# Kernel optimization log

Measured on AMD Instinct MI355X. Metric: run time of the kernel, lower is better.

Reference implementation:

```python
import math
import jax, jax.numpy as jnp
from jax import lax

D_MODEL = 1024
BATCH = 8
SEQ = 2048
DEPTH = 4
DEC_BATCH = 128
DEC_SEQ = 8
PAST_LEN = 16384

SSD_HEAD_DIM = 64
SSD_HEADS = D_MODEL // SSD_HEAD_DIM
SSD_INNER = SSD_HEADS * SSD_HEAD_DIM
SSD_GROUPS = 2
SSD_STATE = 128
SSD_CONV = 4
SSD_CHUNK = 128
SSD_CONV_DIM = SSD_INNER + 2 * SSD_GROUPS * SSD_STATE
DT_MIN = 0.001
DT_MAX = 0.1
SGU_WIDTH = D_MODEL // 2
SGU_GROUPS = 4
SGU_CHUNK = 128
SGU_GW = SGU_WIDTH // SGU_GROUPS
POOL_WIDTH = D_MODEL // 2
POOL_WINDOWS = (2, 4, 8, 16)
POOL_GROUPS = len(POOL_WINDOWS)
POOL_GW = POOL_WIDTH // POOL_GROUPS
POOL_BUF = max(POOL_WINDOWS) - 1
D_FF = -(-8 * D_MODEL // (3 * 256)) * 256
PLE_DIM = 256
N_BRANCH = 3
EPS = 1e-6
O_Z = 0
O_XBC = O_Z + SSD_INNER
O_DT = O_XBC + SSD_CONV_DIM
O_UV = O_DT + SSD_HEADS
O_POOL = O_UV + 2 * SGU_WIDTH
O_GATE = O_POOL + POOL_WIDTH
IN_DIM = O_GATE + N_BRANCH * D_MODEL


def rmsnorm(x, g):
    xf = x.astype(jnp.float32)
    y = xf * lax.rsqrt(jnp.mean(xf * xf, axis=-1, keepdims=True) + EPS)
    return (y * g.astype(jnp.float32)).astype(x.dtype)


def segsum(a):
    cs = jnp.cumsum(a, axis=-1)
    diff = cs[..., :, None] - cs[..., None, :]
    T = a.shape[-1]
    mask = jnp.tril(jnp.ones((T, T), dtype=bool))
    return jnp.where(mask, diff, -jnp.inf)


def ssd_scan(xdt, da, b, c, h0):
    n, L, H, P = xdt.shape
    G, N = b.shape[2], b.shape[3]
    R = H // G
    Q = min(SSD_CHUNK, L)
    Lp = -(-L // Q) * Q
    pad = Lp - L
    if pad:
        pw = ((0, 0), (0, pad), (0, 0), (0, 0))
        xdt = jnp.pad(xdt, pw)
        b = jnp.pad(b, pw)
        c = jnp.pad(c, pw)
        da = jnp.pad(da, ((0, 0), (0, pad), (0, 0)))
    nc = Lp // Q
    X = xdt.reshape(n, nc, Q, G, R, P)
    A = da.reshape(n, nc, Q, G, R).transpose(0, 3, 4, 1, 2)
    Bc = b.reshape(n, nc, Q, G, N)
    Cc = c.reshape(n, nc, Q, G, N)
    A_cs = jnp.cumsum(A, axis=-1)
    Lmat = jnp.exp(segsum(A))
    CB = jnp.einsum('bclgn,bcsgn->bgcls', Cc, Bc)
    y_diag = jnp.einsum('bgrcls,bcsgrp->bclgrp', CB[:, :, None] * Lmat, X)
    decay_states = jnp.exp(A_cs[..., -1:] - A_cs)
    states = jnp.einsum('bclgn,bgrcl,bclgrp->bcgrpn', Bc, decay_states, X)
    states = jnp.concatenate([h0.reshape(n, 1, G, R, P, N), states], axis=1)
    chunk_tot = jnp.pad(A_cs[..., -1], ((0, 0), (0, 0), (0, 0), (1, 0)))
    decay_chunk = jnp.exp(segsum(chunk_tot))
    new_states = jnp.einsum('bgrzc,bcgrpn->bzgrpn', decay_chunk, states)
    prev_states, final = new_states[:, :-1], new_states[:, -1]
    y_off = jnp.einsum('bclgn,bcgrpn,bgrcl->bclgrp', Cc, prev_states, jnp.exp(A_cs))
    y = (y_diag + y_off).reshape(n, Lp, H, P)[:, :L]
    return y, final.reshape(n, H, P, N)


def ssd_branch(z, xbc, dt_raw, conv_buf, h0, conv_w, conv_b, dt_bias, a_log, d_skip, norm_g):
    n, L, _ = xbc.shape
    dtype = xbc.dtype
    f32 = jnp.float32
    xp = jnp.concatenate([conv_buf.astype(dtype), xbc], axis=1)
    new_conv = xp[:, -(SSD_CONV - 1):]
    acc = xp[:, 0:L] * conv_w[0]
    for k in range(1, SSD_CONV):
        acc = acc + xp[:, k:k + L] * conv_w[k]
    xbc_c = jax.nn.silu((acc + conv_b).astype(f32))
    xs = xbc_c[..., :SSD_INNER].reshape(n, L, SSD_HEADS, SSD_HEAD_DIM)
    bs = xbc_c[..., SSD_INNER:SSD_INNER + SSD_GROUPS * SSD_STATE].reshape(n, L, SSD_GROUPS, SSD_STATE)
    cs = xbc_c[..., SSD_INNER + SSD_GROUPS * SSD_STATE:].reshape(n, L, SSD_GROUPS, SSD_STATE)
    dt = jax.nn.softplus(dt_raw.astype(f32) + dt_bias.astype(f32))
    a = -jnp.exp(a_log.astype(f32))
    y, h_last = ssd_scan(xs * dt[..., None], dt * a, bs, cs, h0.astype(f32))
    y = y + d_skip.astype(f32)[:, None] * xs
    y = y.reshape(n, L, SSD_INNER) * jax.nn.silu(z.astype(f32))
    yg = y.reshape(n, L, SSD_GROUPS, SSD_INNER // SSD_GROUPS)
    yg = yg * lax.rsqrt(jnp.mean(yg * yg, axis=-1, keepdims=True) + EPS)
    y = yg.reshape(n, L, SSD_INNER) * norm_g.astype(f32)
    return y.astype(dtype), new_conv, h_last.astype(h0.dtype)


def sgu_branch(uv, ln_g, ln_b, w_sp, b_sp):
    n, L, _ = uv.shape
    dtype = uv.dtype
    f32 = jnp.float32
    a = jax.nn.gelu(uv.astype(f32))
    u, v = a[..., :SGU_WIDTH], a[..., SGU_WIDTH:]
    mu = jnp.mean(v, axis=-1, keepdims=True)
    var = jnp.mean(jnp.square(v - mu), axis=-1, keepdims=True)
    vn = (v - mu) * lax.rsqrt(var + EPS) * ln_g.astype(f32) + ln_b.astype(f32)
    Lp = -(-L // SGU_CHUNK) * SGU_CHUNK
    vp = jnp.pad(vn, ((0, 0), (0, Lp - L), (0, 0)))
    vc = vp.reshape(n, Lp // SGU_CHUNK, SGU_CHUNK, SGU_GROUPS, SGU_GW)
    wm = w_sp.astype(f32) * jnp.tril(jnp.ones((SGU_CHUNK, SGU_CHUNK), f32))
    s = jnp.einsum('gts,bcsgd->bctgd', wm, vc) + b_sp.astype(f32).T[None, None, :, :, None]
    s = s.reshape(n, Lp, SGU_WIDTH)[:, :L]
    return (u * s).astype(dtype), vn.astype(dtype)


def pool_branch(xc, buf, start, pool_w, pool_scale):
    n, L, C = xc.shape
    f32 = jnp.float32
    xf = xc.astype(f32)
    xp = jnp.concatenate([buf.astype(f32), xf], axis=1)
    new_buf = xp[:, -POOL_BUF:].astype(xc.dtype)
    cs = jnp.concatenate([jnp.zeros((n, 1, C), f32), jnp.cumsum(xp, axis=1)], axis=1)
    pos = start + jnp.arange(L)
    means = []
    for g, w in enumerate(POOL_WINDOWS):
        sl = slice(g * POOL_GW, (g + 1) * POOL_GW)
        hi = cs[:, POOL_BUF + 1:POOL_BUF + 1 + L, sl]
        lo = cs[:, POOL_BUF + 1 - w:POOL_BUF + 1 - w + L, sl]
        cnt = jnp.minimum(pos + 1, w).astype(f32)
        means.append((hi - lo) / cnt[None, :, None])
    pooled = jnp.concatenate(means, axis=-1)
    d = (pooled - xf).reshape(n, L, POOL_GROUPS, POOL_GW)
    y = jnp.einsum('blgc,gcd->blgd', d, pool_w.astype(f32)).reshape(n, L, C) * pool_scale.astype(f32)
    return y.astype(xc.dtype), new_buf


def trunk(x, p, conv_state, ssm_state, pool_state, start, W):
    (norm_mix, w_in, conv_w, conv_b, dt_bias, a_log, d_skip, ssd_norm, sgu_ln_g, sgu_ln_b,
     w_spatial, b_spatial, pool_w, pool_scale, w_br_a, w_br_b, w_br_c, w_out, norm_ffn,
     w_gate_up, w_down, norm_ple, w_ple_gate, w_ple_up, final_norm) = W
    n, L, _ = x.shape
    v_from = ((start + L - 1) // SGU_CHUNK) * SGU_CHUNK - start
    convs, ssms, pools, vrows = [], [], [], []
    for i in range(DEPTH):
        h = rmsnorm(x, norm_mix[i])
        proj = h @ w_in[i]
        ya, c_new, s_new = ssd_branch(proj[..., O_Z:O_XBC], proj[..., O_XBC:O_DT], proj[..., O_DT:O_UV],
                                      conv_state[i], ssm_state[i], conv_w[i], conv_b[i], dt_bias[i],
                                      a_log[i], d_skip[i], ssd_norm[i])
        yb, v_new = sgu_branch(proj[..., O_UV:O_POOL], sgu_ln_g[i], sgu_ln_b[i], w_spatial[i], b_spatial[i])
        yc, p_new = pool_branch(proj[..., O_POOL:O_GATE], pool_state[i], start, pool_w[i], pool_scale[i])
        g = jax.nn.sigmoid(proj[..., O_GATE:].astype(jnp.float32)).astype(x.dtype)
        merged = (g[..., :D_MODEL] * (ya @ w_br_a[i])
                  + g[..., D_MODEL:2 * D_MODEL] * (yb @ w_br_b[i])
                  + g[..., 2 * D_MODEL:] * (yc @ w_br_c[i]))
        x = x + merged @ w_out[i]
        h = rmsnorm(x, norm_ffn[i])
        gu = h @ w_gate_up[i]
        x = x + (jax.nn.silu(gu[..., :D_FF]) * gu[..., D_FF:]) @ w_down[i]
        h = rmsnorm(x, norm_ple[i])
        x = x + (p[i] @ w_ple_up[i]) * jax.nn.sigmoid(h @ w_ple_gate[i])
        convs.append(c_new)
        ssms.append(s_new)
        pools.append(p_new)
        vrows.append(v_new[:, v_from:])
    y = rmsnorm(x, final_norm)
    return y, jnp.stack(convs), jnp.stack(ssms), jnp.stack(pools), jnp.stack(vrows)


def setup_inputs(seed: int = 0) -> dict:
    key = jax.random.key(seed)
    keys = list(jax.random.split(key, 32))
    f32 = jnp.float32

    def nrm(k, shape, scale):
        return jax.random.normal(k, shape, f32) * scale

    x_prompt = nrm(keys[0], (BATCH, SEQ, D_MODEL), 1.0)
    x_sample = nrm(keys[1], (DEC_BATCH, DEC_SEQ, D_MODEL), 1.0)
    state_conv = nrm(keys[2], (DEPTH, DEC_BATCH, SSD_CONV - 1, SSD_CONV_DIM), 1.0)
    state_ssm = nrm(keys[3], (DEPTH, DEC_BATCH, SSD_HEADS, SSD_HEAD_DIM, SSD_STATE), 0.3)
    state_pool = nrm(keys[4], (DEPTH, DEC_BATCH, POOL_BUF, POOL_WIDTH), 1.0)
    p_prompt = nrm(keys[5], (DEPTH, BATCH, SEQ, PLE_DIM), 1.0)
    p_sample = nrm(keys[6], (DEPTH, DEC_BATCH, DEC_SEQ, PLE_DIM), 1.0)
    norm_mix = 1.0 + nrm(keys[7], (DEPTH, D_MODEL), 0.02)
    w_in = nrm(keys[8], (DEPTH, D_MODEL, IN_DIM), D_MODEL ** -0.5)
    conv_w = nrm(keys[9], (DEPTH, SSD_CONV, SSD_CONV_DIM), SSD_CONV ** -0.5)
    conv_b = nrm(keys[10], (DEPTH, SSD_CONV_DIM), 0.02)
    dt0 = jnp.exp(jax.random.uniform(keys[11], (DEPTH, SSD_HEADS), f32, math.log(DT_MIN), math.log(DT_MAX)))
    dt_bias = dt0 + jnp.log(-jnp.expm1(-dt0))
    a_log = jnp.log(jax.random.uniform(keys[12], (DEPTH, SSD_HEADS), f32, 1.0, 16.0))
    d_skip = 1.0 + nrm(keys[13], (DEPTH, SSD_HEADS), 0.02)
    ssd_norm = 1.0 + nrm(keys[14], (DEPTH, SSD_INNER), 0.02)
    sgu_ln_g = 1.0 + nrm(keys[15], (DEPTH, SGU_WIDTH), 0.02)
    sgu_ln_b = nrm(keys[16], (DEPTH, SGU_WIDTH), 0.02)
    w_spatial = nrm(keys[17], (DEPTH, SGU_GROUPS, SGU_CHUNK, SGU_CHUNK), SGU_CHUNK ** -0.5)
# ... rest of the reference not shown
```

## Files before the change

kernel.hip:

```cpp
#include <hip/hip_runtime.h>
#include <hip/hip_cooperative_groups.h>
#include <cstdio>
namespace cg = cooperative_groups;

#define LAS __attribute__((address_space(3)))
typedef unsigned short bf16_t;
typedef unsigned char uchar;
typedef short bf16x8 __attribute__((ext_vector_type(8)));
typedef float f32x4 __attribute__((ext_vector_type(4)));
typedef unsigned u32x4 __attribute__((ext_vector_type(4)));
typedef unsigned u32x2 __attribute__((ext_vector_type(2)));

#ifndef MULTI_LAUNCH
#define MULTI_LAUNCH 0
#endif

constexpr int MT = 17408, MPR = 16384, DM = 1024, NPROJ = 7168, NIN = 7424, DFF = 2816;
constexpr float EPS = 1e-6f;
constexpr int NTHR = 512;
constexpr int LDS_BYTES = 143360;
constexpr int C_Z = 0, C_XBC = 1024, C_U = 2560, C_V = 3072, C_POOL = 3584, C_GA = 4096, C_GB = 5120, C_GC = 6144;
constexpr size_t al256(size_t x) { return (x + 255) & ~(size_t)255; }
constexpr size_t WS_WIN = 0;
constexpr size_t WS_WBR = WS_WIN + (size_t)4 * NIN * 1024 * 2;
// ... 268 lines not shown
    bf16x8 At[4][2], B0[2][2], B1[2][2];
    const char* cA = P.pa(cur); const char* cB = P.pb(cur);
    PG8_STAGE(PG8_SB(0, 0), cB, voffB); PG8_STAGE(PG8_SA(0, 0), cA, voffA); PG8_STAGE(PG8_SB(0, 1), cB + hstepB, voffB); PG8_STAGE(PG8_SA(0, 1), cA + hstepA, voffA);
    if (wr == 1) PG8_BAR;
    PG8_WAIT_V(4); PG8_BAR;
    PG8_STAGE(PG8_SB(1, 0), cB + kstep, voffB); PG8_STAGE(PG8_SA(1, 0), cA + kstep, voffA); PG8_STAGE(PG8_SB(1, 1), cB + hstepB + kstep, voffB);
    PG8_WAIT_V(6); PG8_BAR;
    for (;;) {
        const bool has_next = P.next(ui + 1, nxt);
        const char* nA = has_next ? P.pa(nxt) : cA; const char* nB = has_next ? P.pb(nxt) : cB;
        for (int t = 0; t < nt; t += 2) {
            const bool last = (t == nt - 2);
            const char* a1 = cA + (size_t)(t + 1) * kstep;
            const char* a2 = last ? nA : cA + (size_t)(t + 2) * kstep; const char* b2 = last ? nB : cB + (size_t)(t + 2) * kstep;
            const char* a3 = a2 + kstep; const char* b3 = b2 + kstep;
            PG8_LDB(B0, 0, 0); PG8_SCHED; PG8_LDA(At, 0, 0); PG8_STAGE(PG8_SA(1, 1), a1 + hstepA, voffA);
            PG8_WAIT_L(8); PG8_BAR; PG8_WAIT_L(0); PG8_MMA(0, 0, At, B0); PG8_BAR; PG8_SCHED;
            PG8_LDB(B1, 0, 1); PG8_STAGE(PG8_SB(0, 0), b2, voffB);
            PG8_BAR; PG8_WAIT_L(0); PG8_MMA(0, 1, At, B1); PG8_BAR;
            PG8_LDA(At, 0, 1); PG8_STAGE(PG8_SA(0, 0), a2, voffA);
            PG8_BAR; PG8_WAIT_L(0); PG8_MMA(1, 0, At, B0); PG8_BAR; PG8_SCHED;
            PG8_STAGE(PG8_SB(0, 1), b2 + hstepB, voffB);
            PG8_WAIT_V(6); PG8_BAR; PG8_MMA(1, 1, At, B1); PG8_BAR;
            PG8_LDB(B0, 1, 0); PG8_SCHED; PG8_LDA(At, 1, 0); PG8_STAGE(PG8_SA(0, 1), a2 + hstepA, voffA);
            PG8_WAIT_L(8); PG8_BAR; PG8_WAIT_L(0); PG8_MMA(0, 0, At, B0); PG8_BAR; PG8_SCHED;
            PG8_LDB(B1, 1, 1); PG8_STAGE(PG8_SB(1, 0), b3, voffB);
            PG8_BAR; PG8_WAIT_L(0); PG8_MMA(0, 1, At, B1); PG8_BAR;
            PG8_LDA(At, 1, 1); PG8_STAGE(PG8_SA(1, 0), a3, voffA);
            PG8_BAR; PG8_WAIT_L(0); PG8_MMA(1, 0, At, B0); PG8_BAR; PG8_SCHED;
            PG8_STAGE(PG8_SB(1, 1), b3 + hstepB, voffB);
            PG8_WAIT_V(6); PG8_BAR; PG8_MMA(1, 1, At, B1); PG8_BAR;
        }
        epilogue<EPI>(P, acc, cur, wr, wc, fr, fq);
        if (!has_next) break;
        if (EPI != EPI_P3 || cur.seg == 3) {
#pragma unroll
            for (int a = 0; a < 2; ++a)
#pragma unroll
                for (int b = 0; b < 2; ++b)
#pragma unroll
                    for (int m = 0; m < 4; ++m)
#pragma unroll
                        for (int n = 0; n < 2; ++n) acc[a][b][m][n] = (f32x4){0.f, 0.f, 0.f, 0.f};
        }
        cur = nxt; cA = nA; cB = nB; ++ui;
    }
    PG8_WAIT_V(0);
    if (wr == 0) PG8_BAR;
    PG8_BAR;
#undef PG8_SA
#undef PG8_SB
#undef PG8_STAGE
#undef PG8_LDA
#undef PG8_LDB
#undef PG8_MMA
#undef PG8_WAIT_V
#undef PG8_WAIT_L
#undef PG8_BAR
#undef PG8_SCHED
}

template <int NT, int KS>
__device__ __forceinline__ void wmma(const LAS uchar* A, const LAS uchar* B, int pitch, f32x4 (&acc)[NT], int fr, int fq) {
#pragma unroll 1
    for (int ks = 0; ks < KS; ++ks) {
        const bf16x8 a = *(const LAS bf16x8*)(A + fr * pitch + (ks * 32 + fq * 8) * 2);
#pragma unroll
        for (int ni = 0; ni < NT; ++ni) {
            const bf16x8 b = *(const LAS bf16x8*)(B + (ni * 16 + fr) * pitch + (ks * 32 + fq * 8) * 2);
            acc[ni] = __builtin_amdgcn_mfma_f32_16x16x32_bf16(b, a, acc[ni], 0, 0, 0);
        }
    }
}
constexpr int PB = 272;

__device__ __forceinline__ int map_row(int n, int map) {
    if (map == 1) return n < 2560 ? n : (n < 2576 ? 7168 + (n - 2560) : n - 16);
    if (map == 2) { const int up = n >= DFF, nn = up ? n - DFF : n; return 32 * (nn >> 4) + 16 * up + (nn & 15); }
    return n;
}
__device__ __forceinline__ void tr_tile(LAS float* T, const float* src, int N, bf16_t* dst, int ldd, int dcol0, int k0, int n0, int map, const float* gk = nullptr) {
    const int tid = TIDX;
    __syncthreads();
#pragma unroll
    for (int ps = 0; ps < 2; ++ps) { const int r = ps * 32 + (tid >> 4), c4 = (tid & 15) * 4; const int n = n0 + c4;
        f32x4 v = (f32x4){0.f, 0.f, 0.f, 0.f}; if (n < N) v = *(const f32x4*)(src + (size_t)(k0 + r) * N + n);
        if (gk) v = v * gk[k0 + r];
        T[r * 65 + c4 + 0] = v[0]; T[r * 65 + c4 + 1] = v[1]; T[r * 65 + c4 + 2] = v[2]; T[r * 65 + c4 + 3] = v[3]; }
    __syncthreads();
    { const int n = tid >> 3, k8 = (tid & 7) * 8;
        if (n0 + n < N) { u32x4 o; float f[8];
#pragma unroll
            for (int j = 0; j < 8; ++j) f[j] = T[(k8 + j) * 65 + n];
            o.x = cvt_pk_bf16(f[0], f[1]); o.y = cvt_pk_bf16(f[2], f[3]); o.z = cvt_pk_bf16(f[4], f[5]); o.w = cvt_pk_bf16(f[6], f[7]);
            *(u32x4*)(dst + (size_t)map_row(n0 + n, map) * ldd + dcol0 + k0 + k8) = o; } }
}

__device__ __forceinline__ void phase_pre(LAS uchar* lds, const Params& P) {
    const int tid = TIDX, G = GDIM, bid = BIDX;
    uchar* ws = (P.ws + launder_z());
    LAS float* T = (LAS float*)lds;
    constexpr int T_IN = 16 * 113, T_BRA = 256, T_BRB = 128, T_OUT = 256, T_GU = 16 * 88, T_DN = 44 * 16, T_PG = 256, T_PU = 64;
    constexpr int T_L = T_IN + T_BRA + T_BRB + T_OUT + T_GU + T_DN + T_PG + T_PU;
    for (int job = bid; job < 4 * T_L; job += G) {
        const int l = job / T_L; int j = job % T_L;
        if (j < T_IN) { tr_tile(T, PIN(I_WIN) + (size_t)l * 1024 * 7184, 7184, (bf16_t*)(ws + WS_WIN) + (size_t)l * NIN * 1024, 1024, 0, (j / 113) * 64, (j % 113) * 64, 1, PIN(I_NMIX) + (size_t)l * 1024); continue; } j -= T_IN;
        if (j < T_BRA) { tr_tile(T, PIN(I_WBRA) + (size_t)l * 1024 * 1024, 1024, (bf16_t*)(ws + WS_WBR) + (size_t)l * 1024 * 2048, 2048, 0, (j / 16) * 64, (j % 16) * 64, 0); continue; } j -= T_BRA;
        if (j < T_BRB) { tr_tile(T, PIN(I_WBRB) + (size_t)l * 512 * 1024, 1024, (bf16_t*)(ws + WS_WBR) + (size_t)l * 1024 * 2048, 2048, 1024, (j / 16) * 64, (j % 16) * 64, 0); continue; } j -= T_BRB;
        if (j < T_OUT) { tr_tile(T, PIN(I_WOUT) + (size_t)l * 1024 * 1024, 1024, (bf16_t*)(ws + WS_WOUT) + (size_t)l * 1024 * 1024, 1024, 0, (j / 16) * 64, (j % 16) * 64, 0); continue; } j -= T_OUT;
        if (j < T_GU) { tr_tile(T, PIN(I_WGU) + (size_t)l * 1024 * 5632, 5632, (bf16_t*)(ws + WS_WGU) + (size_t)l * 5632 * 1024, 1024, 0, (j / 88) * 64, (j % 88) * 64, 2, PIN(I_NFFN) + (size_t)l * 1024); continue; } j -= T_GU;
        if (j < T_DN) { tr_tile(T, PIN(I_WDN) + (size_t)l * DFF * 1024, 1024, (bf16_t*)(ws + WS_WDN) + (size_t)l * 1024 * DFF, DFF, 0, (j / 16) * 64, (j % 16) * 64, 0); continue; } j -= T_DN;
        if (j < T_PG) { tr_tile(T, PIN(I_WPG) + (size_t)l * 1024 * 1024, 1024, (bf16_t*)(ws + WS_WPG) + (size_t)l * 1024 * 1024, 1024, 0, (j / 16) * 64, (j % 16) * 64, 0, PIN(I_NPLE) + (size_t)l * 1024); continue; } j -= T_PG;
        tr_tile(T, PIN(I_WPU) + (size_t)l * 256 * 1024, 1024, (bf16_t*)(ws + WS_WPU) + (size_t)l * 1024 * 256, 256, 0, (j / 16) * 64, (j % 16) * 64, 0);
    }
    {
        LAS float* PW = (LAS float*)lds;
        LAS float* WC = (LAS float*)(lds + 128 * 129 * 4);
        for (int job = bid; job < 4 * 4 * 16; job += G) {
            const int l = job >> 6, g = (job >> 4) & 3, n0 = (job & 15) * 64;
            __syncthreads();
            for (int e = tid; e < 128 * 128; e += NTHR) { const int c = e >> 7, d = e & 127; PW[c * 129 + d] = PIN(I_POOLW)[((size_t)(l * 4 + g) * 128 + c) * 128 + d] * PIN(I_POOLS)[l * 512 + g * 128 + d]; }
            for (int e = tid; e < 128 * 64; e += NTHR) { const int d = e >> 6, n = e & 63; WC[d * 64 + n] = PIN(I_WBRC)[((size_t)l * 512 + g * 128 + d) * 1024 + n0 + n]; }
            __syncthreads();
            const int c = tid & 127, nq = (tid >> 7) * 16;
            float a[16];
#pragma unroll
            for (int i = 0; i < 16; ++i) a[i] = 0.f;
            for (int d = 0; d < 128; ++d) { const float pw = PW[c * 129 + d];
#pragma unroll
                for (int i = 0; i < 16; ++i) a[i] += pw * WC[d * 64 + nq + i]; }
            bf16_t* dst = (bf16_t*)(ws + WS_WBR) + (size_t)l * 1024 * 2048;
#pragma unroll
            for (int i = 0; i < 16; ++i) dst[(size_t)(n0 + nq + i) * 2048 + 1536 + g * 128 + c] = (bf16_t)(cvt_pk_bf16(a[i], 0.f) & 0xffffu);
        }
    }
    {
        const int lane = tid & 63, wv = tid >> 6;
        bf16_t* XB = (bf16_t*)(ws + WS_XN); float* RSS = (float*)(ws + WS_RSS);
        for (int row = bid * 8 + wv; row < MT; row += G * 8) {
            const float* src = row < MPR ? PIN(I_XP) + (size_t)row * 1024 : PIN(I_XS) + (size_t)(row - MPR) * 1024;
            float ss = 0.f;
#pragma unroll
            for (int i = 0; i < 4; ++i) { const int col = i * 256 + lane * 4; const f32x4 v = *(const f32x4*)(src + col);
                u32x2 o; o.x = cvt_pk_bf16(v[0], v[1]); o.y = cvt_pk_bf16(v[2], v[3]); *(u32x2*)(XB + (size_t)row * 1024 + col) = o;
                const float q0 = bf_lo(o.x), q1 = bf_hi(o.x), q2 = bf_lo(o.y), q3 = bf_hi(o.y); ss += q0 * q0 + q1 * q1 + q2 * q2 + q3 * q3; }
#pragma unroll
            for (int s = 1; s < 64; s <<= 1) ss += shx(ss, s);
            if (lane < 16) RSS[(size_t)row * 16 + lane] = lane == 0 ? ss : 0.f;
        }
    }
    {
        bf16_t* PBF = (bf16_t*)(ws + WS_PBF);
        const size_t n4 = (size_t)4 * MT * 256 / 4;
        for (size_t i = (size_t)bid * NTHR + tid; i < n4; i += (size_t)G * NTHR) {
            const size_t e = i * 4; const int l = (int)(e / ((size_t)MT * 256)); const size_t rem = e % ((size_t)MT * 256); const int row = (int)(rem >> 8), col = (int)(rem & 255);
            const float* src = row < MPR ? PIN(I_PP) + ((size_t)l * MPR + row) * 256 + col : PIN(I_PS) + ((size_t)l * 1024 + (row - MPR)) * 256 + col;
            const f32x4 v = *(const f32x4*)src; u32x2 o; o.x = cvt_pk_bf16(v[0], v[1]); o.y = cvt_pk_bf16(v[2], v[3]); *(u32x2*)(PBF + e) = o;
        }
    }
}

constexpr int L_CS = 0, L_BS = 34816, L_BDT = 69632, L_XT = 104448, L_SB = 121856, L_SC = 139264;
__device__ __forceinline__ int xbc_chan(int cc, int h, int g) { return cc < 64 ? h * 64 + cc : (cc < 192 ? 1024 + g * 128 + (cc - 64) : 1280 + g * 128 + (cc - 192)); }

__device__ __forceinline__ void ssd_prompt(LAS uchar* lds, const Params& P, int l, int b, int h) {
    const int tid = TIDX, lane = tid & 63, w = tid >> 6, fr = lane & 15, fq = lane >> 4, g = h >> 3;
    const bf16_t* PROJ = (const bf16_t*)((P.ws + launder_z()) + WS_PROJ); const float* DT = (const float*)((P.ws + launder_z()) + WS_DT);
    bf16_t* Y = (bf16_t*)((P.ws + launder_z()) + WS_Y); float* SSQ = (float*)((P.ws + launder_z()) + WS_SSQ);
    const float a_h = -__expf(PIN(I_ALOG)[l * 16 + h]), dtb = PIN(I_DTB)[l * 16 + h], Dh = PIN(I_DSKIP)[l * 16 + h];
    f32x4 S[4];
#pragma unroll
    for (int i = 0; i < 4; ++i) S[i] = (f32x4){0.f, 0.f, 0.f, 0.f};
    const int wu = __builtin_amdgcn_readfirstlane(w);
    const bf16_t* xsrc = PROJ + (size_t)(b * 2048) * NPROJ + C_XBC;
    const float* cwp = PIN(I_CONVW) + (size_t)l * 4 * 1536; const float* cbp = PIN(I_CONVB) + (size_t)l * 1536;
    const bf16_t* CBC = (const bf16_t*)((P.ws + launder_z()) + WS_CBC);
    float dN0 = 0.f, dN1 = 0.f;
#define SSD_LD1(cc, i, dst) do { if ((i) == 0) { const int ch_ = h * 64 + wu * 8; \
            _Pragma("unroll") for (int k = 0; k < 5; ++k) { const int pos = (cc) * 128 + 2 * lane - 3 + k; \
                dst[k] = (u32x4){0u, 0u, 0u, 0u}; if (pos >= 0) dst[k] = *(const u32x4*)(xsrc + (size_t)pos * NPROJ + ch_); } } \
        else { const int cgx_ = 8 * (i) + wu; const int col_ = cgx_ < 24 ? g * 128 + (cgx_ - 8) * 8 : 256 + g * 128 + (cgx_ - 24) * 8; \
            const bf16_t* cs_ = CBC + ((size_t)b * 2048 + (cc) * 128 + 2 * lane) * 512 + col_; dst[0] = *(const u32x4*)cs_; dst[1] = *(const u32x4*)(cs_ + 512); } } while (0)
#define SSD_DTLOAD(cc) do { if (w == 0) { dN0 = DT[(size_t)(b * 2048 + (cc) * 128 + 2 * lane) * 16 + h]; dN1 = DT[(size_t)(b * 2048 + (cc) * 128 + 2 * lane + 1) * 16 + h]; } } while (0)
#define SSD_SCAL(sb) do { if (w == 0) { LAS float* acs_ = (LAS float*)(lds + L_SC + (sb) * 2048); \
            const float d0 = softplusf_(dN0 + dtb), d1 = softplusf_(dN1 + dtb); const float a0 = d0 * a_h, a1 = d1 * a_h; float inc = a0 + a1; \
            _Pragma("unroll") for (int s = 1; s < 64; s <<= 1) { const float o = __shfl_up(inc, s, 64); if (lane >= s) inc += o; } \
            const float tot = __shfl(inc, 63, 64); const float c1 = inc, c0 = inc - a1; \
            acs_[2 * lane] = c0; acs_[2 * lane + 1] = c1; acs_[128 + 2 * lane] = d0; acs_[128 + 2 * lane + 1] = d1; \
            acs_[256 + 2 * lane] = __expf(c0); acs_[256 + 2 * lane + 1] = __expf(c1); acs_[384 + 2 * lane] = __expf(tot - c0) * d0; acs_[384 + 2 * lane + 1] = __expf(tot - c1) * d1; } } while (0)
#define SSD_CONV(sb, cc) do { const int lr = 2 * launder_v(lane); const LAS float* decdt_ = (const LAS float*)(lds + L_SC + (sb) * 2048) + 384; \
        u32x4 xr[2][5]; SSD_LD1(cc, 0, xr[0]); \
        _Pragma("unroll") for (int i = 0; i < 5; ++i) { const int cgx = 8 * i + wu; const int ch_ = xbc_chan(cgx * 8, h, g); \
            if (i < 4) SSD_LD1(cc, i + 1, xr[(i + 1) & 1]); \
            float xf[5][8]; \
            _Pragma("unroll") for (int k = 0; k < (i == 0 ? 5 : 2); ++k) { const u32x4 v = xr[i & 1][k]; \
                xf[k][0] = bf_lo(v.x); xf[k][1] = bf_hi(v.x); xf[k][2] = bf_lo(v.y); xf[k][3] = bf_hi(v.y); xf[k][4] = bf_lo(v.z); xf[k][5] = bf_hi(v.z); xf[k][6] = bf_lo(v.w); xf[k][7] = bf_hi(v.w); } \
// ... 12 lines not shown
            else { const int n0 = (cgx - 24) * 8; \
                u32x4 q; q.x = cvt_pk_bf16(o0[0], o0[1]); q.y = cvt_pk_bf16(o0[2], o0[3]); q.z = cvt_pk_bf16(o0[4], o0[5]); q.w = cvt_pk_bf16(o0[6], o0[7]); *(LAS u32x4*)(lds + L_CS + lr * PB + n0 * 2) = q; \
                q.x = cvt_pk_bf16(o1[0], o1[1]); q.y = cvt_pk_bf16(o1[2], o1[3]); q.z = cvt_pk_bf16(o1[4], o1[5]); q.w = cvt_pk_bf16(o1[6], o1[7]); *(LAS u32x4*)(lds + L_CS + (lr + 1) * PB + n0 * 2) = q; } } } while (0)

    __syncthreads();
    SSD_DTLOAD(0);
    SSD_SCAL(0);
    __syncthreads();
    SSD_CONV(0, 0);
#pragma unroll 1
    for (int c = 0; c < 16; ++c) {
        const int grow0 = b * 2048 + c * 128, sb = c & 1;
        LAS float* acs = (LAS float*)(lds + L_SC + sb * 2048); LAS float* dtv = acs + 128; LAS float* eacs = acs + 256;
        __syncthreads();
        if (c < 15) SSD_DTLOAD(c + 1);
        const int lrow = 16 * w + fr, row = grow0 + lrow;
        u32x2 zz[4];
#pragma unroll
        for (int ni = 0; ni < 4; ++ni) zz[ni] = *(const u32x2*)(PROJ + (size_t)row * NPROJ + C_Z + h * 64 + ni * 16 + 4 * fq);
        if (c < 15) SSD_SCAL(sb ^ 1);
        {
            f32x4 cb[8];
#pragma unroll
            for (int i = 0; i < 8; ++i) cb[i] = (f32x4){0.f, 0.f, 0.f, 0.f};
            wmma<8, 4>(lds + L_CS + w * 16 * PB, lds + L_BS, PB, cb, fr, fq);
            __syncthreads();
            const float al = acs[lrow];
#pragma unroll
            for (int ni = 0; ni < 8; ++ni) { const int s0 = ni * 16 + 4 * fq; float mv[4];
#pragma unroll
                for (int e = 0; e < 4; ++e) { const int s = s0 + e; const float dd = fminf(al - acs[s], 0.f); mv[e] = (s <= lrow) ? cb[ni][e] * __expf(dd) * dtv[s] : 0.f; }
                u32x2 o; o.x = cvt_pk_bf16(mv[0], mv[1]); o.y = cvt_pk_bf16(mv[2], mv[3]); *(LAS u32x2*)(lds + L_BS + lrow * PB + s0 * 2) = o; }
        }
        __syncthreads();
        {
            f32x4 y[4];
#pragma unroll
            for (int i = 0; i < 4; ++i) y[i] = (f32x4){0.f, 0.f, 0.f, 0.f};
            if (c > 0) { wmma<4, 4>(lds + L_CS + w * 16 * PB, lds + L_SB, PB, y, fr, fq); const float ea = eacs[lrow];
#pragma unroll
                for (int i = 0; i < 4; ++i) y[i] = y[i] * ea; }
            wmma<4, 4>(lds + L_BS + w * 16 * PB, lds + L_XT, PB, y, fr, fq);
            float ssq = 0.f;
#pragma unroll
            for (int ni = 0; ni < 4; ++ni) { const int p0 = ni * 16 + 4 * fq;
                const f32x4 ng = *(const f32x4*)(PIN(I_SSDN) + (size_t)l * 1024 + h * 64 + p0);
                float zf[4] = {bf_lo(zz[ni].x), bf_hi(zz[ni].x), bf_lo(zz[ni].y), bf_hi(zz[ni].y)}; float ov[4];
#pragma unroll
                for (int e = 0; e < 4; ++e) { const float xs = bf1(*(const LAS bf16_t*)(lds + L_XT + (p0 + e) * PB + lrow * 2)); const float v = (y[ni][e] + Dh * xs) * siluf_(zf[e]); ssq += v * v; ov[e] = v * ng[e]; }
                u32x2 o; o.x = cvt_pk_bf16(ov[0], ov[1]); o.y = cvt_pk_bf16(ov[2], ov[3]); *(u32x2*)(Y + (size_t)row * 2048 + h * 64 + p0) = o; }
            ssq += shx(ssq, 16); ssq += shx(ssq, 32);
            if (fq == 0) SSQ[(size_t)row * 16 + h] = ssq;
        }
        __syncthreads();
        {
            const float et = eacs[127];
#pragma unroll
            for (int i = 0; i < 4; ++i) S[i] = S[i] * et;
            wmma<4, 4>(lds + L_XT + (w >> 1) * 16 * PB, lds + L_BDT + (w & 1) * 64 * PB, PB, S, fr, fq);
            const int p = (w >> 1) * 16 + fr;
#pragma unroll
            for (int ni = 0; ni < 4; ++ni) { const int n0 = (w & 1) * 64 + ni * 16 + 4 * fq; u32x2 o; o.x = cvt_pk_bf16(S[ni][0], S[ni][1]); o.y = cvt_pk_bf16(S[ni][2], S[ni][3]); *(LAS u32x2*)(lds + L_SB + p * PB + n0 * 2) = o; }
        }
        __syncthreads();
        if (c < 15) SSD_CONV(sb ^ 1, c + 1);
    }
#undef SSD_LD1
#undef SSD_DTLOAD
#undef SSD_SCAL
#undef SSD_CONV
    {
        float* dst = (P.out + launder_z()) + O_SSMP + ((size_t)((l * 8 + b) * 16 + h) * 64) * 128; const int p = (w >> 1) * 16 + fr;
#pragma unroll
        for (int ni = 0; ni < 4; ++ni) { const int n0 = (w & 1) * 64 + ni * 16 + 4 * fq; *(f32x4*)(dst + (size_t)p * 128 + n0) = S[ni]; }
    }
}

__device__ __forceinline__ void ssd_sample(LAS uchar* lds, const Params& P, int l, int b, int hp) {
    const int tid = TIDX, half = tid >> 8, t8 = tid & 255, h = hp * 2 + half, g = h >> 3;
    const bf16_t* PROJ = (const bf16_t*)((P.ws + launder_z()) + WS_PROJ); const float* DT = (const float*)((P.ws + launder_z()) + WS_DT);
    bf16_t* Y = (bf16_t*)((P.ws + launder_z()) + WS_Y); float* SSQ = (float*)((P.ws + launder_z()) + WS_SSQ);
    LAS float* xs = (LAS float*)(lds + half * 16384); LAS float* Bv = xs + 512; LAS float* Cv = xs + 1536; LAS float* sdt = xs + 2560; LAS float* sdec = xs + 2568; LAS float* yv = xs + 2576;
    const int row0 = MPR + b * 8;
    __syncthreads();
    for (int cc = t8; cc < 320; cc += 256) {
        const int ch = xbc_chan(cc, h, g);
        float xv[11];
#pragma unroll
        for (int k = 0; k < 3; ++k) xv[k] = PIN(I_SCONV)[((size_t)(l * 128 + b) * 3 + k) * 1536 + ch];
#pragma unroll
        for (int t = 0; t < 8; ++t) xv[3 + t] = bf1(PROJ[(size_t)(row0 + t) * NPROJ + C_XBC + ch]);
        const float w0 = PIN(I_CONVW)[(size_t)(l * 4 + 0) * 1536 + ch], w1 = PIN(I_CONVW)[(size_t)(l * 4 + 1) * 1536 + ch], w2 = PIN(I_CONVW)[(size_t)(l * 4 + 2) * 1536 + ch], w3 = PIN(I_CONVW)[(size_t)(l * 4 + 3) * 1536 + ch];
        const float cb = PIN(I_CONVB)[(size_t)l * 1536 + ch];
#pragma unroll
        for (int t = 0; t < 8; ++t) { const float o = siluf_(cb + w0 * xv[t] + w1 * xv[t + 1] + w2 * xv[t + 2] + w3 * xv[t + 3]);
            if (cc < 64) xs[t * 64 + cc]= o; else if (cc < 192) Bv[t * 128 + cc - 64] = o; else Cv[t * 128 + cc - 192] = o; }
    }
    if (t8 < 8) { const float d = softplusf_(DT[(size_t)(row0 + t8) * 16 + h] + PIN(I_DTB)[l * 16 + h]); sdt[t8] = d; sdec[t8] = __expf(-d * __expf(PIN(I_ALOG)[l * 16 + h])); }
    __syncthreads();
    const int l16 = t8 & 15, pr = t8 >> 4;
    const float* hin = PIN(I_SSSM) + ((size_t)((l * 128 + b) * 16 + h) * 64) * 128;
    float* hout = (P.out + launder_z()) + O_SSMS + ((size_t)((l * 128 + b) * 16 + h) * 64) * 128;
    f32x4 hs[4][2];
#pragma unroll
    for (int pi = 0; pi < 4; ++pi)
#pragma unroll
        for (int it = 0; it < 2; ++it) hs[pi][it] = *(const f32x4*)(hin + (size_t)(pi * 16 + pr) * 128 + it * 64 + l16 * 4);
#pragma unroll 1
    for (int t = 0; t < 8; ++t) {
        const float dec = sdec[t], dtt = sdt[t];
        const f32x4 B0 = *(const LAS f32x4*)(Bv + t * 128 + l16 * 4), B1 = *(const LAS f32x4*)(Bv + t * 128 + 64 + l16 * 4);
        const f32x4 C0 = *(const LAS f32x4*)(Cv + t * 128 + l16 * 4), C1 = *(const LAS f32x4*)(Cv + t * 128 + 64 + l16 * 4);
#pragma unroll
        for (int pi = 0; pi < 4; ++pi) { const float xd = xs[t * 64 + pi * 16 + pr] * dtt;
            hs[pi][0] = hs[pi][0] * dec + B0 * xd; hs[pi][1] = hs[pi][1] * dec + B1 * xd;
            const f32x4 q = hs[pi][0] * C0 + hs[pi][1] * C1; float yp = q[0] + q[1] + q[2] + q[3];
            yp += shx(yp, 1); yp += shx(yp, 2); yp += shx(yp, 4); yp += shx(yp, 8);
            if (l16 == 0) yv[t * 64 + pi * 16 + pr] = yp; }
    }
#pragma unroll
    for (int pi = 0; pi < 4; ++pi)
#pragma unroll
        for (int it = 0; it < 2; ++it) *(f32x4*)(hout + (size_t)(pi * 16 + pr) * 128 + it * 64 + l16 * 4) = hs[pi][it];
    __syncthreads();
    {
        const int t = t8 >> 5, p0 = (t8 & 31) * 2, row = row0 + t; const float Dh = PIN(I_DSKIP)[l * 16 + h];
        const unsigned zz = *(const unsigned*)(PROJ + (size_t)row * NPROJ + C_Z + h * 64 + p0);
        const float v0 = (yv[t * 64 + p0] + Dh * xs[t * 64 + p0]) * siluf_(bf_lo(zz)), v1 = (yv[t * 64 + p0 + 1] + Dh * xs[t * 64 + p0 + 1]) * siluf_(bf_hi(zz));
        float ssq = v0 * v0 + v1 * v1;
        ssq += shx(ssq, 1); ssq += shx(ssq, 2); ssq += shx(ssq, 4); ssq += shx(ssq, 8); ssq += shx(ssq, 16);
        *(unsigned*)(Y + (size_t)row * 2048 + h * 64 + p0) = cvt_pk_bf16(v0 * PIN(I_SSDN)[(size_t)l * 1024 + h * 64 + p0], v1 * PIN(I_SSDN)[(size_t)l * 1024 + h * 64 + p0 + 1]);
        if ((t8 & 31) == 0) SSQ[(size_t)row * 16 + h] = ssq;
    }
}

__device__ __forceinline__ void sgu_prompt(LAS uchar* lds, const Params& P, int l, int b, int c, int g) {
    const int tid = TIDX, lane = tid & 63, w = tid >> 6, fr = lane & 15, fq = lane >> 4;
    const bf16_t* PROJ = (const bf16_t*)((P.ws + launder_z()) + WS_PROJ); bf16_t* Y = (bf16_t*)((P.ws + launder_z()) + WS_Y);
    LAS float* smu = (LAS float*)(lds + 69632); LAS float* srs = smu + 128;
    const int grow0 = b * 2048 + c * 128;
    __syncthreads();
    {
        const int r = tid >> 2, q = tid & 3; const bf16_t* src = PROJ + (size_t)(grow0 + r) * NPROJ + C_V + q * 128;
        float s = 0.f, s2 = 0.f;
#pragma unroll
        for (int i = 0; i < 16; ++i) { const u32x4 v = *(const u32x4*)(src + i * 8);
            const float f[8] = {bf_lo(v.x), bf_hi(v.x), bf_lo(v.y), bf_hi(v.y), bf_lo(v.z), bf_hi(v.z), bf_lo(v.w), bf_hi(v.w)};
#pragma unroll
            for (int j = 0; j < 8; ++j) { s += f[j]; s2 += f[j] * f[j]; } }
        s += shx(s, 1); s += shx(s, 2); s2 += shx(s2, 1); s2 += shx(s2, 2);
        const float mu = s * (1.0f / 512.0f), var = fmaxf(s2 * (1.0f / 512.0f) - mu * mu, 0.f);
        if (q == 0) { smu[r] = mu; srs[r] = rsqrtf(var + EPS); }
        const float* wsrc = PIN(I_WSP) + ((size_t)(l * 4 + g) * 128 + r) * 128 + q * 32;
#pragma unroll
        for (int i = 0; i < 4; ++i) { const f32x4 a = *(const f32x4*)(wsrc + i * 8), bb = *(const f32x4*)(wsrc + i * 8 + 4); const int s0 = q * 32 + i * 8;
            u32x4 o; o.x = cvt_pk_bf16(s0 + 0 <= r ? a[0] : 0.f, s0 + 1 <= r ? a[1] : 0.f); o.y = cvt_pk_bf16(s0 + 2 <= r ? a[2] : 0.f, s0 + 3 <= r ? a[3] : 0.f);
            o.z = cvt_pk_bf16(s0 + 4 <= r ? bb[0] : 0.f, s0 + 5 <= r ? bb[1] : 0.f); o.w = cvt_pk_bf16(s0 + 6 <= r ? bb[2] : 0.f, s0 + 7 <= r ? bb[3] : 0.f);
            *(LAS u32x4*)(lds + r * PB + s0 * 2) = o; }
    }
    __syncthreads();
    {
        const int r = tid >> 2, q = tid & 3; const bf16_t* src = PROJ + (size_t)(grow0 + r) * NPROJ + C_V + g * 128 + q * 32;
        const float mu = smu[r], rs = srs[r];
        const float* lg = PIN(I_LNG) + (size_t)l * 512 + g * 128 + q * 32; const float* lb = PIN(I_LNB) + (size_t)l * 512 + g * 128 + q * 32;
        float* vout = (P.out + launder_z()) + O_VP + ((size_t)(l * 8 + b) * 128 + r) * 512 + g * 128 + q * 32;
#pragma unroll
        for (int i = 0; i < 4; ++i) { const u32x4 v = *(const u32x4*)(src + i * 8);
            const float f[8] = {bf_lo(v.x), bf_hi(v.x), bf_lo(v.y), bf_hi(v.y), bf_lo(v.z), bf_hi(v.z), bf_lo(v.w), bf_hi(v.w)}; float vn[8];
#pragma unroll
            for (int j = 0; j < 8; ++j) { vn[j] = (f[j] - mu) * rs * lg[i * 8 + j] + lb[i * 8 + j];
                *(LAS bf16_t*)(lds + 34816 + (q * 32 + i * 8 + j) * PB + r * 2) = (bf16_t)(cvt_pk_bf16(vn[j], 0.f) & 0xffffu); }
            if (c == 15) { *(f32x4*)(vout + i * 8) = (f32x4){vn[0], vn[1], vn[2], vn[3]}; *(f32x4*)(vout + i * 8 + 4) = (f32x4){vn[4], vn[5], vn[6], vn[7]}; } }
    }
    __syncthreads();
    {
        f32x4 acc[8];
#pragma unroll
        for (int i = 0; i < 8; ++i) acc[i] = (f32x4){0.f, 0.f, 0.f, 0.f};
        wmma<8, 4>(lds + w * 16 * PB, lds + 34816, PB, acc, fr, fq);
        const int t = 16 * w + fr, row = grow0 + t; const float bs = PIN(I_BSP)[(size_t)(l * 4 + g) * 128 + t];
#pragma unroll
        for (int ni = 0; ni < 8; ++ni) { const int d0 = ni * 16 + 4 * fq; const u32x2 uu = *(const u32x2*)(PROJ + (size_t)row * NPROJ + C_U + g * 128 + d0);
            u32x2 o; o.x = cvt_pk_bf16(bf_lo(uu.x) * (acc[ni][0] + bs), bf_hi(uu.x) * (acc[ni][1] + bs)); o.y = cvt_pk_bf16(bf_lo(uu.y) * (acc[ni][2] + bs), bf_hi(uu.y) * (acc[ni][3] + bs));
            *(u32x2*)(Y + (size_t)row * 2048 + 1024 + g * 128 + d0) = o; }
    }
}

__device__ __forceinline__ void sgu_sample(LAS uchar* lds, const Params& P, int l, int b) {
    const int tid = TIDX, lane = tid & 63, w = tid >> 6, ch = tid, g = ch >> 7;
    const bf16_t* PROJ = (const bf16_t*)((P.ws + launder_z()) + WS_PROJ); bf16_t* Y = (bf16_t*)((P.ws + launder_z()) + WS_Y);
// ... 170 lines not shown
__device__ __forceinline__ void xcd_barrier(const XcdBarrier& b) {
    asm volatile("s_waitcnt vmcnt(0)" ::: "memory");
    __syncthreads();
    if (threadIdx.x == 0) {
        unsigned* bar = b.bar + launder_z(); const unsigned bx = (unsigned)launder_s((int)b.x);
        __builtin_amdgcn_s_waitcnt(0);
        unsigned nloc = b.st[0], nx = b.st[1];
        if (nloc == 0u) { xcd_barrier_complete(bar, bx, nloc, nx); b.st[0] = nloc; b.st[1] = nx; }
        const unsigned old = xb_add(&bar[XB_XSUB(bx)], 1u);
        const unsigned gen = old / nloc;
        if (old + 1u == (gen + 1u) * nloc) {
            __builtin_amdgcn_fence(__ATOMIC_RELEASE, "agent");
            asm volatile("s_waitcnt vmcnt(0)" ::: "memory");
            const unsigned og = xb_add(&bar[XB_TOP], 1u);
            const unsigned tg = og / nx;
            if (og + 1u == (tg + 1u) * nx) xb_add(&bar[XB_TOPGEN], 1u);
            else XB_SPIN(xb_ld(&bar[XB_TOPGEN]) == tg, bar);
            __builtin_amdgcn_fence(__ATOMIC_ACQUIRE, "agent");
            xb_add(&bar[XB_XGEN(bx)], 1u);
            asm volatile("s_waitcnt vmcnt(0)" ::: "memory");
        } else {
            XB_SPIN(xb_ld(&bar[XB_XGEN(bx)]) == gen, bar);
            __builtin_amdgcn_fence(__ATOMIC_ACQUIRE, "agent");
            asm volatile("s_waitcnt vmcnt(0)" ::: "memory");
        }
    }
    __syncthreads();
}

__device__ __forceinline__ void run_phase(LAS uchar* lds, const Params& P, int ph) {
    uchar* ws = (P.ws + launder_z());
    float* RSS = (float*)(ws + WS_RSS);
    if (ph == 0) { phase_pre(lds, P); return; }
    if (ph == 30) {
        const int tid = TIDX, lane = tid & 63, wv = tid >> 6; const bf16_t* XB = (const bf16_t*)(ws + WS_XN); const float* fg = PIN(I_FN);
        for (int row = BIDX * 8 + wv; row < MT; row += GDIM * 8) { const float r = rownorm(RSS + (size_t)12 * MT * 16, row);
#pragma unroll
            for (int i = 0; i < 4; ++i) { const int col = i * 256 + lane * 4; const u32x2 xo = *(const u32x2*)(XB + (size_t)row * 1024 + col); const f32x4 gg = *(const f32x4*)(fg + col);
                *(f32x4*)((P.out + launder_z()) + O_Y + (size_t)row * 1024 + col) = (f32x4){bf_lo(xo.x) * r * gg[0], bf_hi(xo.x) * r * gg[1], bf_lo(xo.y) * r * gg[2], bf_hi(xo.y) * r * gg[3]}; } }
        return; }
    const int l = ph >= 2 ? (ph - 2) / 7 : 0, s = ph >= 2 ? (ph - 2) % 7 : -1;
    if (s == 1) { phase_convbc(P, l); { XcdBarrier xb; xb.bar = (unsigned*)(ws + WS_BAR); xb.x = xb_xcc_id(); xb.st = (volatile LAS unsigned*)(lds + LDS_BYTES); xcd_barrier(xb); } phase_mixer(lds, P, l); return; }
    bf16_t* xn_cur = (bf16_t*)(ws + ((l & 1) ? WS_XN2 : WS_XN)); bf16_t* xn_alt = (bf16_t*)(ws + ((l & 1) ? WS_XN : WS_XN2));
#define GINIT GPh g; g.G = GDIM; g.c = BIDX; g.nseg = 1; g.nlay = 1; g.a_lay = 0; g.b_lay = 0; g.nM = MT / 256; \
    g.rss = nullptr; g.rss_next = nullptr; g.XS = xn_cur; g.XD = xn_cur; g.O = nullptr; g.DT = (float*)(ws + WS_DT); \
    g.PROJ = (const bf16_t*)(ws + WS_PROJ); g.SSQ = (const float*)(ws + WS_SSQ); g.UPB = nullptr; \
    g.A = xn_cur; g.lda = 1024; g.ldb = 1024; g.K = 1024; g.nN = 4;
    switch (s) {
    case -1: { GINIT g.A = (const bf16_t*)(ws + WS_PBF); g.Bt = (const bf16_t*)(ws + WS_WPU); g.lda = 256; g.ldb = 256; g.K = 256; g.nlay = 4; g.a_lay = (size_t)MT * 256; g.b_lay = (size_t)1024 * 256;
        g.O = (bf16_t*)(ws + WS_UP); gemm_phase<EPI_UP>(lds, g); } break;
    case 0: { GINIT g.Bt = (const bf16_t*)(ws + WS_WIN) + (size_t)l * NIN * 1024; g.nN = NIN / 256;
        g.rss = RSS + (size_t)(3 * l) * MT * 16; g.O = (bf16_t*)(ws + WS_PROJ); gemm_phase<EPI_P1>(lds, g); } break;
    case 2: { GINIT g.A = (const bf16_t*)(ws + WS_Y); g.Bt = (const bf16_t*)(ws + WS_WBR) + (size_t)l * 1024 * 2048; g.lda = 2048; g.ldb = 2048; g.K = 512; g.nseg = 4;
        g.O = (bf16_t*)(ws + WS_MRG); g.nM = 64; gemm_phase<EPI_P3>(lds, g); mini_gemm<EPI_P3>(lds, g); } break;
    case 3: { GINIT g.A = (const bf16_t*)(ws + WS_MRG); g.Bt = (const bf16_t*)(ws + WS_WOUT) + (size_t)l * 1024 * 1024;
        g.rss_next = RSS + (size_t)(3 * l + 1) * MT * 16; g.nM = 64; gemm_phase<EPI_P4>(lds, g); mini_gemm<EPI_P4>(lds, g); } break;
    case 4: { GINIT g.Bt = (const bf16_t*)(ws + WS_WGU) + (size_t)l * 5632 * 1024; g.nN = 22;
        g.rss = RSS + (size_t)(3 * l + 1) * MT * 16; g.O = (bf16_t*)(ws + WS_ACT); gemm_phase<EPI_P5>(lds, g); } break;
    case 5: { GINIT g.A = (const bf16_t*)(ws + WS_ACT); g.Bt = (const bf16_t*)(ws + WS_WDN) + (size_t)l * 1024 * DFF; g.lda = DFF; g.ldb = DFF; g.K = DFF;
        g.rss_next = RSS + (size_t)(3 * l + 2) * MT * 16; g.nM = 64; gemm_phase<EPI_P6>(lds, g); mini_gemm<EPI_P6>(lds, g); } break;
    default: { GINIT g.Bt = (const bf16_t*)(ws + WS_WPG) + (size_t)l * 1024 * 1024;
        g.rss = RSS + (size_t)(3 * l + 2) * MT * 16; g.rss_next = RSS + (size_t)(3 * l + 3) * MT * 16; g.XD = xn_alt;
        g.UPB = (const bf16_t*)(ws + WS_UP) + (size_t)l * MT * 1024; g.nM = 64; gemm_phase<EPI_P7>(lds, g); mini_gemm<EPI_P7>(lds, g); } break;
    }
#undef GINIT
}

__global__ void __launch_bounds__(NTHR, 2) hybrid_fwd(Params P) {
    extern __shared__ __attribute__((aligned(16))) uchar smem[];
    LAS uchar* lds = (LAS uchar*)smem;
    cg::grid_group grid = cg::this_grid();
    volatile LAS unsigned* st = (volatile LAS unsigned*)(lds + LDS_BYTES);
    if (threadIdx.x < 4) st[threadIdx.x] = 0u;
    __syncthreads();
    const XcdBarrier xbar = xcd_barrier_post((unsigned*)(P.ws + WS_BAR), st);
    for (int ph = P.ph_lo; ph < P.ph_hi; ++ph) {
        int nrep_ = 1;
#ifdef PROBE_REP
        { const int s_ = ph >= 2 && ph < 30 ? (ph - 2) % 7 : (ph == 0 ? 7 : (ph == 1 ? 8 : 9)); if ((PROBE_REP >> s_) & 1) nrep_ = 2; }
#endif
#pragma unroll 1
        for (int r_ = 0; r_ < nrep_; ++r_) { run_phase(lds, P, ph); __syncthreads(); }
        if (ph + 1 < P.ph_hi) {
            if (ph == P.ph_lo) {
                asm volatile("s_waitcnt vmcnt(0)" ::: "memory");
                __syncthreads();
                if (threadIdx.x < 64) { __builtin_amdgcn_fence(__ATOMIC_RELEASE, "agent"); asm volatile("s_waitcnt vmcnt(0)" ::: "memory"); }
                __syncthreads();
                grid.sync();
                if (threadIdx.x < 64) { __builtin_amdgcn_fence(__ATOMIC_ACQUIRE, "agent"); asm volatile("s_waitcnt vmcnt(0)" ::: "memory"); }
                __syncthreads();
            } else xcd_barrier(xbar);
        }
    }
}

extern "C" void kernel_launch(void* const* d_in, const int* in_sizes, int n_in, void* d_out, int out_size, void* d_ws, size_t ws_size, hipStream_t stream) {
    static int grid = 0;
    if (grid == 0) {
        if (n_in != 32 || (size_t)out_size != O_END || ws_size < WS_END) { fprintf(stderr, "kernel_launch: shape mismatch n_in %d out %d (want %zu) ws %zu (want %zu)\n", n_in, out_size, (size_t)O_END, ws_size, (size_t)WS_END); grid = -1; return; }
        int dev = 0, cus = 0, per_cu = 0;
        hipGetDevice(&dev); hipDeviceGetAttribute(&cus, hipDeviceAttributeMultiprocessorCount, dev);
        if (hipFuncSetAttribute((const void*)hybrid_fwd, hipFuncAttributeMaxDynamicSharedMemorySize, LDS_BYTES + 16) != hipSuccess) { fprintf(stderr, "kernel_launch: hipFuncSetAttribute failed\n"); grid = -1; return; }
        hipOccupancyMaxActiveBlocksPerMultiprocessor(&per_cu, (const void*)hybrid_fwd, NTHR, LDS_BYTES + 16);
        if (per_cu < 1) { fprintf(stderr, "kernel_launch: occupancy query says %d blocks per CU\n", per_cu); per_cu = 1; }
        grid = cus * 1;
        fprintf(stderr, "kernel_launch: cus %d per_cu %d grid %d\n", cus, per_cu, grid);
    }
    if (grid < 0) return;
    hipMemsetAsync((char*)d_ws + WS_BAR, 0, 16384, stream);
    Params p{};
    for (int i = 0; i < 32; ++i) p.in[i] = (const float*)d_in[i];
    p.out = (float*)d_out; p.ws = (uchar*)d_ws;
#if MULTI_LAUNCH
    for (int ph = 0; ph < 31; ++ph) { p.ph_lo = ph; p.ph_hi = ph + 1; hipLaunchKernelGGL(hybrid_fwd, dim3(grid), dim3(NTHR), LDS_BYTES + 16, stream, p); }
#else
    p.ph_lo = 0; p.ph_hi = 31;
    void* args[] = {&p};
    hipError_t e = hipLaunchCooperativeKernel((const void*)hybrid_fwd, dim3(grid), dim3(NTHR), args, LDS_BYTES + 16, stream);
    if (e != hipSuccess) fprintf(stderr, "cooperative launch failed: %s (grid %d)\n", hipGetErrorString(e), grid);
#endif
}
```

Measured before the change: 5.605 ms.

## Widen weight-transpose tiles, prefetch SSM state early, use XCD barrier after pre-phase

```diff
diff --git a/kernel.hip b/kernel.hip
--- a/kernel.hip
+++ b/kernel.hip
@@ -374,36 +374,41 @@
 __device__ __forceinline__ void tr_tile(LAS float* T, const float* src, int N, bf16_t* dst, int ldd, int dcol0, int k0, int n0, int map, const float* gk = nullptr) {
     const int tid = TIDX;
     __syncthreads();
-#pragma unroll
-    for (int ps = 0; ps < 2; ++ps) { const int r = ps * 32 + (tid >> 4), c4 = (tid & 15) * 4; const int n = n0 + c4;
-        f32x4 v = (f32x4){0.f, 0.f, 0.f, 0.f}; if (n < N) v = *(const f32x4*)(src + (size_t)(k0 + r) * N + n);
-        if (gk) v = v * gk[k0 + r];
-        T[r * 65 + c4 + 0] = v[0]; T[r * 65 + c4 + 1] = v[1]; T[r * 65 + c4 + 2] = v[2]; T[r * 65 + c4 + 3] = v[3]; }
-    __syncthreads();
-    { const int n = tid >> 3, k8 = (tid & 7) * 8;
-        if (n0 + n < N) { u32x4 o; float f[8];
-#pragma unroll
-            for (int j = 0; j < 8; ++j) f[j] = T[(k8 + j) * 65 + n];
-            o.x = cvt_pk_bf16(f[0], f[1]); o.y = cvt_pk_bf16(f[2], f[3]); o.z = cvt_pk_bf16(f[4], f[5]); o.w = cvt_pk_bf16(f[6], f[7]);
-            *(u32x4*)(dst + (size_t)map_row(n0 + n, map) * ldd + dcol0 + k0 + k8) = o; } }
+    f32x4 v[8];
+    { const int c4 = (tid & 63) * 4, n = n0 + c4;
+#pragma unroll
+        for (int ps = 0; ps < 8; ++ps) { const int r = ps * 8 + (tid >> 6); v[ps] = (f32x4){0.f, 0.f, 0.f, 0.f}; if (n < N) v[ps] = *(const f32x4*)(src + (size_t)(k0 + r) * N + n); }
+#pragma unroll
+        for (int ps = 0; ps < 8; ++ps) { const int r = ps * 8 + (tid >> 6); f32x4 w = v[ps];
+            if (gk) w = w * gk[k0 + r];
+            T[r * 257 + c4 + 0] = w[0]; T[r * 257 + c4 + 1] = w[1]; T[r * 257 + c4 + 2] = w[2]; T[r * 257 + c4 + 3] = w[3]; } }
+    __syncthreads();
+    { const int n = tid >> 1, kh = (tid & 1) * 32;
+        if (n0 + n < N) { bf16_t* drow = dst + (size_t)map_row(n0 + n, map) * ldd + dcol0 + k0 + kh;
+#pragma unroll
+            for (int q = 0; q < 4; ++q) { float f[8];
+#pragma unroll
+                for (int jj = 0; jj < 8; ++jj) f[jj] = T[(kh + q * 8 + jj) * 257 + n];
+                u32x4 o; o.x = cvt_pk_bf16(f[0], f[1]); o.y = cvt_pk_bf16(f[2], f[3]); o.z = cvt_pk_bf16(f[4], f[5]); o.w = cvt_pk_bf16(f[6], f[7]);
+                *(u32x4*)(drow + q * 8) = o; } } }
 }
 
 __device__ __forceinline__ void phase_pre(LAS uchar* lds, const Params& P) {
     const int tid = TIDX, G = GDIM, bid = BIDX;
     uchar* ws = (P.ws + launder_z());
     LAS float* T = (LAS float*)lds;
-    constexpr int T_IN = 16 * 113, T_BRA = 256, T_BRB = 128, T_OUT = 256, T_GU = 16 * 88, T_DN = 44 * 16, T_PG = 256, T_PU = 64;
+    constexpr int T_IN = 16 * 29, T_BRA = 16 * 4, T_BRB = 8 * 4, T_OUT = 16 * 4, T_GU = 16 * 22, T_DN = 44 * 4, T_PG = 16 * 4, T_PU = 4 * 4;
     constexpr int T_L = T_IN + T_BRA + T_BRB + T_OUT + T_GU + T_DN + T_PG + T_PU;
     for (int job = bid; job < 4 * T_L; job += G) {
         const int l = job / T_L; int j = job % T_L;
-        if (j < T_IN) { tr_tile(T, PIN(I_WIN) + (size_t)l * 1024 * 7184, 7184, (bf16_t*)(ws + WS_WIN) + (size_t)l * NIN * 1024, 1024, 0, (j / 113) * 64, (j % 113) * 64, 1, PIN(I_NMIX) + (size_t)l * 1024); continue; } j -= T_IN;
-        if (j < T_BRA) { tr_tile(T, PIN(I_WBRA) + (size_t)l * 1024 * 1024, 1024, (bf16_t*)(ws + WS_WBR) + (size_t)l * 1024 * 2048, 2048, 0, (j / 16) * 64, (j % 16) * 64, 0); continue; } j -= T_BRA;
-        if (j < T_BRB) { tr_tile(T, PIN(I_WBRB) + (size_t)l * 512 * 1024, 1024, (bf16_t*)(ws + WS_WBR) + (size_t)l * 1024 * 2048, 2048, 1024, (j / 16) * 64, (j % 16) * 64, 0); continue; } j -= T_BRB;
-        if (j < T_OUT) { tr_tile(T, PIN(I_WOUT) + (size_t)l * 1024 * 1024, 1024, (bf16_t*)(ws + WS_WOUT) + (size_t)l * 1024 * 1024, 1024, 0, (j / 16) * 64, (j % 16) * 64, 0); continue; } j -= T_OUT;
-        if (j < T_GU) { tr_tile(T, PIN(I_WGU) + (size_t)l * 1024 * 5632, 5632, (bf16_t*)(ws + WS_WGU) + (size_t)l * 5632 * 1024, 1024, 0, (j / 88) * 64, (j % 88) * 64, 2, PIN(I_NFFN) + (size_t)l * 1024); continue; } j -= T_GU;
-        if (j < T_DN) { tr_tile(T, PIN(I_WDN) + (size_t)l * DFF * 1024, 1024, (bf16_t*)(ws + WS_WDN) + (size_t)l * 1024 * DFF, DFF, 0, (j / 16) * 64, (j % 16) * 64, 0); continue; } j -= T_DN;
-        if (j < T_PG) { tr_tile(T, PIN(I_WPG) + (size_t)l * 1024 * 1024, 1024, (bf16_t*)(ws + WS_WPG) + (size_t)l * 1024 * 1024, 1024, 0, (j / 16) * 64, (j % 16) * 64, 0, PIN(I_NPLE) + (size_t)l * 1024); continue; } j -= T_PG;
-        tr_tile(T, PIN(I_WPU) + (size_t)l * 256 * 1024, 1024, (bf16_t*)(ws + WS_WPU) + (size_t)l * 1024 * 256, 256, 0, (j / 16) * 64, (j % 16) * 64, 0);
+        if (j < T_IN) { tr_tile(T, PIN(I_WIN) + (size_t)l * 1024 * 7184, 7184, (bf16_t*)(ws + WS_WIN) + (size_t)l * NIN * 1024, 1024, 0, (j / 29) * 64, (j % 29) * 256, 1, PIN(I_NMIX) + (size_t)l * 1024); continue; } j -= T_IN;
+        if (j < T_BRA) { tr_tile(T, PIN(I_WBRA) + (size_t)l * 1024 * 1024, 1024, (bf16_t*)(ws + WS_WBR) + (size_t)l * 1024 * 2048, 2048, 0, (j / 4) * 64, (j % 4) * 256, 0); continue; } j -= T_BRA;
+        if (j < T_BRB) { tr_tile(T, PIN(I_WBRB) + (size_t)l * 512 * 1024, 1024, (bf16_t*)(ws + WS_WBR) + (size_t)l * 1024 * 2048, 2048, 1024, (j / 4) * 64, (j % 4) * 256, 0); continue; } j -= T_BRB;
+        if (j < T_OUT) { tr_tile(T, PIN(I_WOUT) + (size_t)l * 1024 * 1024, 1024, (bf16_t*)(ws + WS_WOUT) + (size_t)l * 1024 * 1024, 1024, 0, (j / 4) * 64, (j % 4) * 256, 0); continue; } j -= T_OUT;
+        if (j < T_GU) { tr_tile(T, PIN(I_WGU) + (size_t)l * 1024 * 5632, 5632, (bf16_t*)(ws + WS_WGU) + (size_t)l * 5632 * 1024, 1024, 0, (j / 22) * 64, (j % 22) * 256, 2, PIN(I_NFFN) + (size_t)l * 1024); continue; } j -= T_GU;
+        if (j < T_DN) { tr_tile(T, PIN(I_WDN) + (size_t)l * DFF * 1024, 1024, (bf16_t*)(ws + WS_WDN) + (size_t)l * 1024 * DFF, DFF, 0, (j / 4) * 64, (j % 4) * 256, 0); continue; } j -= T_DN;
+        if (j < T_PG) { tr_tile(T, PIN(I_WPG) + (size_t)l * 1024 * 1024, 1024, (bf16_t*)(ws + WS_WPG) + (size_t)l * 1024 * 1024, 1024, 0, (j / 4) * 64, (j % 4) * 256, 0, PIN(I_NPLE) + (size_t)l * 1024); continue; } j -= T_PG;
+        tr_tile(T, PIN(I_WPU) + (size_t)l * 256 * 1024, 1024, (bf16_t*)(ws + WS_WPU) + (size_t)l * 1024 * 256, 256, 0, (j / 4) * 64, (j % 4) * 256, 0);
     }
     {
         LAS float* PW = (LAS float*)lds;
@@ -582,6 +587,13 @@
     bf16_t* Y = (bf16_t*)((P.ws + launder_z()) + WS_Y); float* SSQ = (float*)((P.ws + launder_z()) + WS_SSQ);
     LAS float* xs = (LAS float*)(lds + half * 16384); LAS float* Bv = xs + 512; LAS float* Cv = xs + 1536; LAS float* sdt = xs + 2560; LAS float* sdec = xs + 2568; LAS float* yv = xs + 2576;
     const int row0 = MPR + b * 8;
+    const int l16 = t8 & 15, pr = t8 >> 4;
+    const float* hin = PIN(I_SSSM) + ((size_t)((l * 128 + b) * 16 + h) * 64) * 128;
+    f32x4 hs[4][2];
+#pragma unroll
+    for (int pi = 0; pi < 4; ++pi)
+#pragma unroll
+        for (int it = 0; it < 2; ++it) hs[pi][it] = *(const f32x4*)(hin + (size_t)(pi * 16 + pr) * 128 + it * 64 + l16 * 4);
     __syncthreads();
     for (int cc = t8; cc < 320; cc += 256) {
         const int ch = xbc_chan(cc, h, g);
@@ -598,14 +610,7 @@
     }
     if (t8 < 8) { const float d = softplusf_(DT[(size_t)(row0 + t8) * 16 + h] + PIN(I_DTB)[l * 16 + h]); sdt[t8] = d; sdec[t8] = __expf(-d * __expf(PIN(I_ALOG)[l * 16 + h])); }
     __syncthreads();
-    const int l16 = t8 & 15, pr = t8 >> 4;
-    const float* hin = PIN(I_SSSM) + ((size_t)((l * 128 + b) * 16 + h) * 64) * 128;
     float* hout = (P.out + launder_z()) + O_SSMS + ((size_t)((l * 128 + b) * 16 + h) * 64) * 128;
-    f32x4 hs[4][2];
-#pragma unroll
-    for (int pi = 0; pi < 4; ++pi)
-#pragma unroll
-        for (int it = 0; it < 2; ++it) hs[pi][it] = *(const f32x4*)(hin + (size_t)(pi * 16 + pr) * 128 + it * 64 + l16 * 4);
 #pragma unroll 1
     for (int t = 0; t < 8; ++t) {
         const float dec = sdec[t], dtt = sdt[t];
@@ -942,15 +947,8 @@
 #pragma unroll 1
         for (int r_ = 0; r_ < nrep_; ++r_) { run_phase(lds, P, ph); __syncthreads(); }
         if (ph + 1 < P.ph_hi) {
-            if (ph == P.ph_lo) {
-                asm volatile("s_waitcnt vmcnt(0)" ::: "memory");
-                __syncthreads();
-                if (threadIdx.x < 64) { __builtin_amdgcn_fence(__ATOMIC_RELEASE, "agent"); asm volatile("s_waitcnt vmcnt(0)" ::: "memory"); }
-                __syncthreads();
-                grid.sync();
-                if (threadIdx.x < 64) { __builtin_amdgcn_fence(__ATOMIC_ACQUIRE, "agent"); asm volatile("s_waitcnt vmcnt(0)" ::: "memory"); }
-                __syncthreads();
-            } else xcd_barrier(xbar);
+            if (P.ph_lo < 0) grid.sync();
+            xcd_barrier(xbar);
         }
     }
 }
```

Result: no change. 5.572 ms (-0.6%).
